# Performance work log

Hardware: AMD Instinct MI355X
Metric: run time of the kernel (lower is better)

## Reference

```python
import jax, jax.numpy as jnp
from jax import lax

D_MODEL = 4096
BATCH = 1
SEQ = 16384
DEPTH = 1

MIX_WIDTH = D_MODEL
POOL_WIDTH = D_MODEL // 4
POOL_WINDOWS = (2, 4, 8, 16)
POOL_GROUPS = len(POOL_WINDOWS)
POOL_GROUP_DIM = POOL_WIDTH // POOL_GROUPS
HEAD_DIM = 128
N_HEADS = (MIX_WIDTH - POOL_WIDTH) // HEAD_DIM
N_KV = 4
HPG = N_HEADS // N_KV
KV_WIDTH = N_KV * HEAD_DIM
ROT_DIM = HEAD_DIM // 4
ROPE_THETA = 500000.0
CMP_LEN = 32
CMP_STRIDE = 16
CMP_HIDDEN = 256
SLC_LEN = 64
SLC_TOPK = 16
WIN = 512
Q_BLOCK = 128
D_FF = 11008
CONV_W = 3
PLE_DIM = 256
EPS = 1e-6
NEG = -1e30
BIG = 1e9
OFF_Q = POOL_WIDTH
OFF_KV = OFF_Q + N_HEADS * HEAD_DIM
OFF_G = OFF_KV + 6 * KV_WIDTH
IN_WIDTH = OFF_G + 3 * N_HEADS


def rms_norm(x, w):
    xf = x.astype(jnp.float32)
    y = xf * lax.rsqrt(jnp.mean(xf * xf, axis=-1, keepdims=True) + EPS)
    return (y * w.astype(jnp.float32)).astype(x.dtype)


def rope_partial(x, pos):
    half = ROT_DIM // 2
    inv = ROPE_THETA ** (-jnp.arange(0, ROT_DIM, 2, dtype=jnp.float32) / ROT_DIM)
    ang = pos.astype(jnp.float32)[..., None] * inv
    cos = jnp.cos(ang)[:, :, None, :].astype(x.dtype)
    sin = jnp.sin(ang)[:, :, None, :].astype(x.dtype)
    x1 = x[..., :half]
    x2 = x[..., half:ROT_DIM]
    return jnp.concatenate([x1 * cos - x2 * sin, x2 * cos + x1 * sin, x[..., ROT_DIM:]], axis=-1)


def masked_softmax(s, mask):
    s = jnp.where(mask, s.astype(jnp.float32), NEG)
    return jax.nn.softmax(s, axis=-1) * mask.astype(jnp.float32)


def pool_mixer(u, w_pool, scale):
    B, S, _ = u.shape
    ug = u.reshape(B, S, POOL_GROUPS, POOL_GROUP_DIM).astype(jnp.float32)
    t1 = jnp.arange(1, S + 1, dtype=jnp.float32)
    outs = []
    for gi, w in enumerate(POOL_WINDOWS):
        ch = ug[:, :, gi]
        c = jnp.cumsum(ch, axis=1)
        prev = jnp.pad(c, ((0, 0), (w, 0), (0, 0)))[:, :S]
        cnt = jnp.minimum(t1, float(w))[None, :, None]
        outs.append((c - prev) / cnt - ch)
    m = jnp.stack(outs, axis=2).astype(u.dtype)
    y = jnp.einsum("bsgc,gcd->bsgd", m, w_pool).reshape(B, S, POOL_WIDTH)
    return y * scale


def compress_blocks(kv, pos_emb, w1, w2):
    B, S = kv.shape[:2]
    n_cmp = (S - CMP_LEN) // CMP_STRIDE + 1
    idx = jnp.arange(n_cmp)[:, None] * CMP_STRIDE + jnp.arange(CMP_LEN)[None, :]
    blocks = kv[:, idx] + pos_emb[None, None, :, None, :]
    blocks = blocks.transpose(0, 1, 3, 2, 4).reshape(B, n_cmp, N_KV, CMP_LEN * HEAD_DIM)
    return jax.nn.gelu(blocks @ w1) @ w2


def nsa_attention(q, k_cmp, v_cmp, k_slc, v_slc, k_win, v_win, gates):
    B, S = q.shape[:2]
    n_cmp = k_cmp.shape[1]
    n_slc = S // SLC_LEN
    topk = min(SLC_TOPK, n_slc)
    r = SLC_LEN // CMP_STRIDE
    c = CMP_LEN // CMP_STRIDE
    scale = HEAD_DIM ** -0.5
    cmp_end = jnp.arange(n_cmp) * CMP_STRIDE + CMP_LEN - 1
    kb = k_slc.reshape(B, n_slc, SLC_LEN, N_KV, HEAD_DIM).transpose(0, 3, 1, 2, 4)
    vb = v_slc.reshape(B, n_slc, SLC_LEN, N_KV, HEAD_DIM).transpose(0, 3, 1, 2, 4)
    kw = jnp.pad(k_win, ((0, 0), (WIN, 0), (0, 0), (0, 0)))
    vw = jnp.pad(v_win, ((0, 0), (WIN, 0), (0, 0), (0, 0)))
    bi = jnp.arange(B)[:, None, None, None]
    gi = jnp.arange(N_KV)[None, :, None, None]
    blk_ids = jnp.arange(n_slc)
    pad_imp = r * n_slc + 4 - n_cmp

    def block(qb):
        s0 = qb * Q_BLOCK
        t = s0 + jnp.arange(Q_BLOCK)
        qx = lax.dynamic_slice_in_dim(q, s0, Q_BLOCK, axis=1).reshape(B, Q_BLOCK, N_KV, HPG, HEAD_DIM)
        s_c = jnp.einsum("bqghd,bngd->bghqn", qx, k_cmp) * scale
        p_c = masked_softmax(s_c, cmp_end[None, :] <= t[:, None])
        o_c = jnp.einsum("bghqn,bngd->bqghd", p_c.astype(v_cmp.dtype), v_cmp)
        imp = jnp.pad(p_c.sum(axis=2), ((0, 0), (0, 0), (0, 0), (0, pad_imp)))
        imp_slc = jnp.zeros(imp.shape[:3] + (n_slc,), jnp.float32)
        for m in range(r):
            for n in range(c):
                o = m + n
                imp_slc = imp_slc + imp[..., o:o + r * n_slc:r]
        cur = (t // SLC_LEN)[:, None]
        jj = blk_ids[None, :]
        forced = (jj == 0) | (jj == cur) | (jj == cur - 1)
        sel = jnp.where(jj > cur, NEG, jnp.where(forced, BIG, imp_slc))
        _, idx = lax.top_k(sel, topk)
        ks = kb[bi, gi, idx].reshape(B, N_KV, Q_BLOCK, topk * SLC_LEN, HEAD_DIM)
        vs = vb[bi, gi, idx].reshape(B, N_KV, Q_BLOCK, topk * SLC_LEN, HEAD_DIM)
        kpos = (idx[..., None] * SLC_LEN + jnp.arange(SLC_LEN)).reshape(B, N_KV, 1, Q_BLOCK, topk * SLC_LEN)
        s_s = jnp.einsum("bqghd,bgqkd->bghqk", qx, ks) * scale
        p_s = masked_softmax(s_s, kpos <= t[None, None, None, :, None])
        o_s = jnp.einsum("bghqk,bgqkd->bqghd", p_s.astype(vs.dtype), vs)
        kband = lax.dynamic_slice_in_dim(kw, s0, WIN + Q_BLOCK, axis=1)
        vband = lax.dynamic_slice_in_dim(vw, s0, WIN + Q_BLOCK, axis=1)
        kp = s0 - WIN + jnp.arange(WIN + Q_BLOCK)
        m_w = (kp[None, :] <= t[:, None]) & (kp[None, :] > t[:, None] - WIN) & (kp[None, :] >= 0)
        s_w = jnp.einsum("bqghd,bkgd->bghqk", qx, kband) * scale
        p_w = masked_softmax(s_w, m_w)
        o_w = jnp.einsum("bghqk,bkgd->bqghd", p_w.astype(vband.dtype), vband)
        g = lax.dynamic_slice_in_dim(gates, s0, Q_BLOCK, axis=1)
        shp = (B, Q_BLOCK, N_HEADS, HEAD_DIM)
        out = (g[..., 0:1] * o_c.reshape(shp) + g[..., 1:2] * o_s.reshape(shp)
               + g[..., 2:3] * o_w.reshape(shp))
        return out.reshape(B, Q_BLOCK, N_HEADS * HEAD_DIM)

    out = lax.map(block, jnp.arange(S // Q_BLOCK))
    return out.transpose(1, 0, 2, 3).reshape(B, S, N_HEADS * HEAD_DIM)


def causal_dwconv(a, w, b):
    S = a.shape[1]
    ap = jnp.pad(a, ((0, 0), (CONV_W - 1, 0), (0, 0)))
    y = b
    for k in range(CONV_W):
        y = y + ap[:, k:k + S] * w[k]
    return y


def setup_inputs(seed: int = 0) -> dict:
    key = jax.random.key(seed)
    ks = jax.random.split(key, 32)

    def nrm(k, shape, s):
        return jax.random.normal(k, shape, jnp.float32) * s

    def gain(k, shape):
        return 1.0 + 0.02 * jax.random.normal(k, shape, jnp.float32)

    L = DEPTH
    return {
        "x": nrm(ks[0], (BATCH, SEQ, D_MODEL), 1.0),
        "p": nrm(ks[1], (DEPTH, BATCH, SEQ, PLE_DIM), 1.0),
        "positions": jnp.broadcast_to(jnp.arange(SEQ, dtype=jnp.int32)[None, :], (BATCH, SEQ)),
        "norm1_w": gain(ks[2], (L, D_MODEL)),
        "w_in": nrm(ks[3], (L, D_MODEL, IN_WIDTH), D_MODEL ** -0.5),
        "w_pool": nrm(ks[4], (L, POOL_GROUPS, POOL_GROUP_DIM, POOL_GROUP_DIM), POOL_GROUP_DIM ** -0.5),
        "pool_scale": gain(ks[5], (L, POOL_WIDTH)),
        "q_norm_w": gain(ks[6], (L, HEAD_DIM)),
        "k_norm_cmp_w": gain(ks[7], (L, HEAD_DIM)),
        "k_norm_slc_w": gain(ks[8], (L, HEAD_DIM)),
        "k_norm_win_w": gain(ks[9], (L, HEAD_DIM)),
        "cmp_pos_k": nrm(ks[10], (L, CMP_LEN, HEAD_DIM), 0.02),
        "cmp_pos_v": nrm(ks[11], (L, CMP_LEN, HEAD_DIM), 0.02),
        "cmp_k_w1": nrm(ks[12], (L, CMP_LEN * HEAD_DIM, CMP_HIDDEN), (CMP_LEN * HEAD_DIM) ** -0.5),
        "cmp_k_w2": nrm(ks[13], (L, CMP_HIDDEN, HEAD_DIM), CMP_HIDDEN ** -0.5),
        "cmp_v_w1": nrm(ks[14], (L, CMP_LEN * HEAD_DIM, CMP_HIDDEN), (CMP_LEN * HEAD_DIM) ** -0.5),
        "cmp_v_w2": nrm(ks[15], (L, CMP_HIDDEN, HEAD_DIM), CMP_HIDDEN ** -0.5),
        "w_o": nrm(ks[16], (L, MIX_WIDTH, D_MODEL), MIX_WIDTH ** -0.5),
        "norm2_w": gain(ks[17], (L, D_MODEL)),
        "w_ffn_in": nrm(ks[18], (L, D_MODEL, 2 * D_FF), D_MODEL ** -0.5),
        "conv_w": nrm(ks[19], (L, CONV_W, D_FF), CONV_W ** -0.5),
        "conv_b": nrm(ks[20], (L, D_FF), 0.01),
        "w_ffn_out": nrm(ks[21], (L, D_FF, D_MODEL), D_FF ** -0.5),
        "w_ple_proj": nrm(ks[22], (L, PLE_DIM, D_MODEL), PLE_DIM ** -0.5),
        "ple_norm_w": gain(ks[23], (L, D_MODEL)),
        "ple_gate_norm_w": gain(ks[24], (L, D_MODEL)),
        "w_ple_gate": nrm(ks[25], (L, D_MODEL, D_MODEL), D_MODEL ** -0.5),
    }


def reference(x, p, positions, norm1_w, w_in, w_pool, pool_scale, q_norm_w, k_norm_cmp_w, k_norm_slc_w,
              k_norm_win_w, cmp_pos_k, cmp_pos_v, cmp_k_w1, cmp_k_w2, cmp_v_w1, cmp_v_w2, w_o, norm2_w,
              w_ffn_in, conv_w, conv_b, w_ffn_out, w_ple_proj, ple_norm_w, ple_gate_norm_w, w_ple_gate):
    B, S, _ = x.shape
    n_cmp = (S - CMP_LEN) // CMP_STRIDE + 1
    cmp_end = jnp.arange(n_cmp) * CMP_STRIDE + CMP_LEN - 1
    pos_cmp = positions[:, cmp_end]
    h = x
    for i in range(DEPTH):
        xn = rms_norm(h, norm1_w[i])
        z = xn @ w_in[i]

        def kv(j):
            return z[..., OFF_KV + j * KV_WIDTH:OFF_KV + (j + 1) * KV_WIDTH].reshape(B, S, N_KV, HEAD_DIM)

        u = z[..., :POOL_WIDTH]
        q = z[..., OFF_Q:OFF_KV].reshape(B, S, N_HEADS, HEAD_DIM)
        q = rope_partial(rms_norm(q, q_norm_w[i]), positions)
        kc = compress_blocks(kv(0), cmp_pos_k[i], cmp_k_w1[i], cmp_k_w2[i])
        kc = rope_partial(rms_norm(kc, k_norm_cmp_w[i]), pos_cmp)
        vc = compress_blocks(kv(1), cmp_pos_v[i], cmp_v_w1[i], cmp_v_w2[i])
        k_s = rope_partial(rms_norm(kv(2), k_norm_slc_w[i]), positions)
        v_s = kv(3)
        k_w = rope_partial(rms_norm(kv(4), k_norm_win_w[i]), positions)
        v_w = kv(5)
        gates = jax.nn.sigmoid(z[..., OFF_G:].astype(jnp.float32)).astype(x.dtype).reshape(B, S, N_HEADS, 3)
        o_attn = nsa_attention(q, kc, vc, k_s, v_s, k_w, v_w, gates)
        o_pool = pool_mixer(u, w_pool[i], pool_scale[i])
        h = h + jnp.concatenate([o_pool, o_attn], axis=-1) @ w_o[i]
        hn = rms_norm(h, norm2_w[i])
        ab = hn @ w_ffn_in[i]
        a = causal_dwconv(ab[..., :D_FF], conv_w[i], conv_b[i])
        h = h + (jax.nn.silu(a) * ab[..., D_FF:]) @ w_ffn_out[i]
        e = rms_norm(p[i] @ w_ple_proj[i], ple_norm_w[i])
        g = jax.nn.sigmoid(rms_norm(h, ple_gate_norm_w[i]) @ w_ple_gate[i])
        h = h + e * g
    return h
```

## Files before the change

### kernel.hip

```cpp
#include <hip/hip_runtime.h>
#include <cstdio>
#include <cstdint>

#ifndef PROBE_DBL
#define PROBE_DBL 0
#endif
#define REP(k) _Pragma("unroll") for (int rep_ = 0; rep_ < 1 + ((PROBE_DBL >> (k)) & 1); ++rep_)
#ifndef MK_ONE_LAUNCH
#define MK_ONE_LAUNCH 1
#endif

#define LAS __attribute__((address_space(3)))
typedef unsigned short bf16_t;
typedef short bf16x8 __attribute__((ext_vector_type(8)));
typedef short s16x4 __attribute__((ext_vector_type(4)));
typedef float f32x2 __attribute__((ext_vector_type(2)));
typedef float f32x4 __attribute__((ext_vector_type(4)));
typedef float f32x16 __attribute__((ext_vector_type(16)));
typedef unsigned u32x2 __attribute__((ext_vector_type(2)));
typedef unsigned u32x4 __attribute__((ext_vector_type(4)));

constexpr int S_ = 16384, DM = 4096, INW = 7240, LDZ = 7424, POOLW = 1024, NH = 24, NKV = 4, HPG = 6, HD = 128;
constexpr int OFF_Q = 1024, OFF_KV = 4096, OFF_G = 7168, DFF = 11008, NFI = 22016, PLE = 256, NGATE = 72;
constexpr int ZROWS = S_ + 64, XNROWS = S_ + 256, CHUNK = 8192;
constexpr float EPS = 1e-6f;
constexpr float SM_C = 0.08838834764831845f * 1.4426950408889634f;
constexpr int NWAVES = 8, NTHREADS = 512;

constexpr size_t al256(size_t x) { return (x + 255) / 256 * 256; }
constexpr size_t WS_CTL   = 0;
constexpr size_t CTL_BYTES = 262144;
constexpr size_t WS_SSQ1 = WS_CTL + 65536, WS_SSQ2 = WS_CTL + 131072;
constexpr size_t WS_WIN   = WS_CTL + CTL_BYTES;
constexpr size_t WS_WO    = WS_WIN + al256((size_t)LDZ * DM * 2);
constexpr size_t WS_WFI   = WS_WO + al256((size_t)DM * DM * 2);
constexpr size_t WS_WFO   = WS_WFI + al256((size_t)NFI * DM * 2);
constexpr size_t WS_WG    = WS_WFO + al256((size_t)DM * DFF * 2);
constexpr size_t WS_WPLE  = WS_WG + al256((size_t)DM * DM * 2);
constexpr size_t WS_WPOOL = WS_WPLE + al256((size_t)DM * PLE * 2);
constexpr size_t WS_WC1K  = WS_WPOOL + al256((size_t)1024 * 256 * 2);
constexpr size_t WS_WC1V  = WS_WC1K + al256((size_t)256 * 4096 * 2);
constexpr size_t WS_COS   = WS_WC1V + al256((size_t)256 * 4096 * 2);
constexpr size_t WS_SIN   = WS_COS + al256((size_t)S_ * 16 * 4);
constexpr size_t WS_TAB   = WS_SIN + al256((size_t)S_ * 16 * 4);
constexpr size_t WS_XNP   = WS_TAB + 4096;
constexpr size_t WS_XN    = WS_XNP + (size_t)2 * DM * 2;
constexpr size_t WS_PB    = WS_XN + al256((size_t)XNROWS * DM * 2);
constexpr size_t WS_R     = WS_PB + al256((size_t)S_ * PLE * 2);
constexpr size_t WS_Z     = WS_R;
constexpr size_t WS_M     = WS_Z + al256((size_t)ZROWS * LDZ * 2);
constexpr size_t WS_G     = WS_M + al256((size_t)S_ * POOLW * 2);
constexpr size_t WS_H1    = WS_G + al256((size_t)S_ * NGATE * 4);
constexpr size_t WS_KC    = WS_H1 + al256((size_t)8192 * 256 * 4);
constexpr size_t WS_VC    = WS_KC + al256((size_t)4 * 1024 * 128 * 2);
constexpr size_t WS_L     = WS_VC + al256((size_t)4 * 1024 * 128 * 2);
constexpr size_t WS_OACC  = WS_L + al256((size_t)S_ * NH * 4);
constexpr size_t WS_IMPP  = WS_OACC + al256((size_t)S_ * 3072 * 4);
constexpr size_t WS_IMPF  = WS_IMPP + al256((size_t)S_ * 4 * 256 * 4);
constexpr size_t WS_BM    = WS_IMPF + al256((size_t)S_ * 4 * 256 * 4);
constexpr size_t WS_MIX   = WS_BM + al256((size_t)S_ * 4 * 8 * 4);
constexpr size_t WS_END_A = WS_MIX + al256((size_t)S_ * DM * 2);
constexpr size_t WS_ERAW  = WS_R;
constexpr size_t WS_ACT   = WS_ERAW + al256((size_t)S_ * DM * 2);
constexpr size_t WS_ERSTD = WS_ACT + al256((size_t)S_ * DFF * 2);
constexpr size_t WS_END_B = WS_ERSTD + al256((size_t)S_ * 4);
// ... 114 lines not shown
    __device__ __forceinline__ const char* a_base(const Unit& u) const { return A + (size_t)u.pm * 256 * lda * 2; }
    __device__ __forceinline__ const char* b_base(const Unit& u) const { return B + (size_t)u.pn * 256 * ldb * 2; }
    __device__ __forceinline__ size_t kpairA() const { return 256; }
};
struct GPool {
    const char* A; const char* B; unsigned lda, ldb; int nt;
    __device__ __forceinline__ const char* a_base(const Unit& u) const { return A + (size_t)u.pm * 256 * lda * 2 + (size_t)u.pn * 512; }
    __device__ __forceinline__ const char* b_base(const Unit& u) const { return B + (size_t)u.pn * 256 * ldb * 2; }
    __device__ __forceinline__ size_t kpairA() const { return 256; }
};
struct GCmp {
    const char* Z; const char* Bk; const char* Bv; unsigned lda, ldb; int nt;
    __device__ __forceinline__ const char* a_base(const Unit& u) const { const int which = u.pm >> 4, g = (u.pm >> 2) & 3, rt = u.pm & 3;
        return Z + (size_t)(OFF_KV + which * 512 + g * 128) * 2 + (size_t)rt * 256 * lda * 2; }
    __device__ __forceinline__ const char* b_base(const Unit& u) const { return (u.pm >> 4) ? Bv : Bk; }
    __device__ __forceinline__ size_t kpairA() const { return (size_t)LDZ * 2; }
};

struct EpiBf16 {
    static constexpr bool PERM = true;
    bf16_t* O; int ldc;
    __device__ __forceinline__ void operator()(const f32x4 (&acc)[2][2][4][2], const Unit& u, int wr, int wc, int fr, int fq) const {
        const int row0 = u.pm * BM + wr * 64 + fr, col0 = u.pn * BM + wc * 32 + 8 * fq;
#pragma unroll
        for (int ai = 0; ai < 2; ++ai)
#pragma unroll
            for (int m = 0; m < 4; ++m) { bf16_t* rowp = O + (size_t)(row0 + ai * HALF + m * 16) * ldc + col0;
#pragma unroll
                for (int bj = 0; bj < 2; ++bj) { const f32x4 v0 = acc[ai][bj][m][0], v1 = acc[ai][bj][m][1];
                    u32x4 w; w.x = cvt_pk_bf16(v0[0], v0[1]); w.y = cvt_pk_bf16(v0[2], v0[3]); w.z = cvt_pk_bf16(v1[0], v1[1]); w.w = cvt_pk_bf16(v1[2], v1[3]);
                    *(u32x4*)(rowp + bj * HALF) = w; } }
    }
};
struct EpiBf16Scale {
    static constexpr bool PERM = true;
    bf16_t* O; int ldc; const float* colscale;
    __device__ __forceinline__ void operator()(const f32x4 (&acc)[2][2][4][2], const Unit& u, int wr, int wc, int fr, int fq) const {
        const int row0 = u.pm * BM + wr * 64 + fr, col0 = u.pn * BM + wc * 32 + 8 * fq;
#pragma unroll
        for (int bj = 0; bj < 2; ++bj) { const f32x4 s0 = *(const f32x4*)(colscale + col0 + bj * HALF), s1 = *(const f32x4*)(colscale + col0 + bj * HALF + 4);
#pragma unroll
            for (int ai = 0; ai < 2; ++ai)
#pragma unroll
                for (int m = 0; m < 4; ++m) { bf16_t* rowp = O + (size_t)(row0 + ai * HALF + m * 16) * ldc + col0;
                    const f32x4 v0 = acc[ai][bj][m][0] * s0, v1 = acc[ai][bj][m][1] * s1;
                    u32x4 w; w.x = cvt_pk_bf16(v0[0], v0[1]); w.y = cvt_pk_bf16(v0[2], v0[3]); w.z = cvt_pk_bf16(v1[0], v1[1]); w.w = cvt_pk_bf16(v1[2], v1[3]);
                    *(u32x4*)(rowp + bj * HALF) = w; } }
    }
};
struct EpiResF32 {
    static constexpr bool PERM = false;
    const float* base; float* C; int ldc; int row_off;
    __device__ __forceinline__ void operator()(const f32x4 (&acc)[2][2][4][2], const Unit& u, int wr, int wc, int fr, int fq) const {
        const int row0 = u.pm * BM + wr * 64 + fr + row_off, col0 = u.pn * BM + wc * 32 + 4 * fq;
#pragma unroll
        for (int ai = 0; ai < 2; ++ai)
#pragma unroll
            for (int m = 0; m < 4; ++m) { const size_t off = (size_t)(row0 + ai * HALF + m * 16) * ldc + col0;
#pragma unroll
                for (int bj = 0; bj < 2; ++bj)
#pragma unroll
                    for (int n = 0; n < 2; ++n) { const f32x4 b = *(const f32x4*)(base + off + bj * HALF + n * 16); *(f32x4*)(C + off + bj * HALF + n * 16) = b + acc[ai][bj][m][n]; }
                asm volatile("" ::: "memory"); }
    }
};
struct EpiResNorm {
// ... 48 lines not shown
#pragma unroll
                for (int bj = 0; bj < 2; ++bj)
#pragma unroll
                    for (int n = 0; n < 2; ++n) { f32x4 v = acc[ai][bj][m][n] + bvv[bj][n];
#pragma unroll
                        for (int j = 0; j < 4; ++j) { const float xx = v[j], uu = 0.7978845608028654f * (xx + 0.044715f * xx * xx * xx); const float th = 1.0f - 2.0f / (1.0f + __expf(2.0f * uu)); v[j] = 0.5f * xx * (1.0f + th); }
                        *(f32x4*)(rowp + bj * HALF + n * 16) = v; } }
    }
};
struct EpiGate {
    static constexpr bool PERM = false;
    float* C; const bf16_t* eraw; const float* erstd; const float* pw; const float* ssq; int ldc;
    __device__ __forceinline__ void operator()(const f32x4 (&acc)[2][2][4][2], const Unit& u, int wr, int wc, int fr, int fq) const {
        const int row0 = u.pm * BM + wr * 64 + fr, col0 = u.pn * BM + wc * 32 + 4 * fq;
        f32x4 wv[2][2];
#pragma unroll
        for (int bj = 0; bj < 2; ++bj)
#pragma unroll
            for (int n = 0; n < 2; ++n) wv[bj][n] = *(const f32x4*)(pw + col0 + bj * HALF + n * 16);
        f32x4 bv[2][2][2]; u32x2 ev[2][2][2]; float rsv[2], rgv[2];
#pragma unroll
        for (int bj = 0; bj < 2; ++bj)
#pragma unroll
            for (int n = 0; n < 2; ++n) { bv[0][bj][n] = *(const f32x4*)(C + (size_t)row0 * ldc + col0 + bj * HALF + n * 16); ev[0][bj][n] = *(const u32x2*)(eraw + (size_t)row0 * ldc + col0 + bj * HALF + n * 16); }
        rsv[0] = erstd[row0]; rgv[0] = ssq[row0];
#pragma unroll
        for (int rg = 0; rg < 8; ++rg) { const int ai = rg >> 2, m = rg & 3; const int row = row0 + ai * HALF + m * 16; const size_t off = (size_t)row * ldc + col0;
            if (rg < 7) { const int ai2 = (rg + 1) >> 2, m2 = (rg + 1) & 3; const int row2 = row0 + ai2 * HALF + m2 * 16; const size_t off2 = (size_t)row2 * ldc + col0;
#pragma unroll
                for (int bj = 0; bj < 2; ++bj)
#pragma unroll
                    for (int n = 0; n < 2; ++n) { bv[(rg + 1) & 1][bj][n] = *(const f32x4*)(C + off2 + bj * HALF + n * 16); ev[(rg + 1) & 1][bj][n] = *(const u32x2*)(eraw + off2 + bj * HALF + n * 16); }
                rsv[(rg + 1) & 1] = erstd[row2]; rgv[(rg + 1) & 1] = ssq[row2]; }
            const float rs = rsv[rg & 1], rg_ = rsqrtf(rgv[rg & 1] * (1.0f / DM) + EPS);
#pragma unroll
            for (int bj = 0; bj < 2; ++bj)
#pragma unroll
                for (int n = 0; n < 2; ++n) { const f32x4 b = bv[rg & 1][bj][n]; const u32x2 e = ev[rg & 1][bj][n]; const f32x4 a = acc[ai][bj][m][n]; f32x4 o;
                    o[0] = b[0] + bf_lo(e.x) * rs * wv[bj][n][0] * sigmoidf_(a[0] * rg_); o[1] = b[1] + bf_hi(e.x) * rs * wv[bj][n][1] * sigmoidf_(a[1] * rg_);
                    o[2] = b[2] + bf_lo(e.y) * rs * wv[bj][n][2] * sigmoidf_(a[2] * rg_); o[3] = b[3] + bf_hi(e.y) * rs * wv[bj][n][3] * sigmoidf_(a[3] * rg_);
                    *(f32x4*)(C + off + bj * HALF + n * 16) = o; }
        }
    }
};
struct GFfn {
    const char* A; const char* B; unsigned lda, ldb; int nt;
    __device__ __forceinline__ const char* a_base(const Unit& u) const { return A + ((long)u.pm * 254 - 2) * (long)lda * 2; }
    __device__ __forceinline__ const char* b_base(const Unit& u) const { return B + (size_t)u.pn * 256 * ldb * 2; }
    __device__ __forceinline__ size_t kpairA() const { return 256; }
};
template <int CTRL> __device__ __forceinline__ float dpp_f(float v) { return __int_as_float(__builtin_amdgcn_update_dpp(0, __float_as_int(v), CTRL, 0xf, 0xf, false)); }
struct EpiFfn {
    static constexpr bool PERM = true;
    bf16_t* ACT; const float* cw; const float* cb; LAS float* X; const float* ssq;
    __device__ __forceinline__ void operator()(const f32x4 (&acc)[2][2][4][2], const Unit& u, int wr, int wc, int fr, int fq) const {
        const int colw = wc * 32 + 8 * fq;
        float rsv[2][4];
#pragma unroll
        for (int ai = 0; ai < 2; ++ai)
#pragma unroll
            for (int m = 0; m < 4; ++m) { const long t = (long)u.pm * 254 - 2 + ai * HALF + wr * 64 + m * 16 + fr; rsv[ai][m] = (t >= 0 && t < S_) ? rsqrtf(ssq[t] * (1.0f / DM) + EPS) : 0.f; }
        if (fr >= 14) {
#pragma unroll
            for (int ai = 0; ai < 2; ++ai)
#pragma unroll
                for (int n = 0; n < 2; ++n) *(LAS f32x4*)(X + ((2 * ai + wr) * 2 + (fr - 14)) * 128 + colw + 4 * n) = acc[ai][0][3][n] * rsv[ai][3];
        }
// ... 223 lines not shown
    const int hq = MODE == MODE_SLC ? g * HPG + r32 % 6 : g * HPG + hp * 2 + (r32 >> 4);
    const int tlast = MODE == MODE_SLC ? ((t0 + 39) < S_ ? (t0 + 39) : S_ - 1) : t0 + 127;
    const bf16_t* Kb; const bf16_t* Vb; long ldk;
    if (MODE == MODE_CMP) { Kb = a.KC + (size_t)g * 1024 * HD; Vb = a.VC + (size_t)g * 1024 * HD; ldk = HD; }
    else if (MODE == MODE_WIN) { Kb = a.Z + OFF_KV + 4 * 512 + g * HD; Vb = a.Z + OFF_KV + 5 * 512 + g * HD; ldk = LDZ; }
    else { Kb = a.Z + OFF_KV + 2 * 512 + g * HD; Vb = a.Z + OFF_KV + 3 * 512 + g * HD; ldk = LDZ; }
    int j0, j1;
    if (MODE == MODE_CMP) { j0 = 0; j1 = (((t0 + 127 - 31) >> 4) >> 6) + 1; }
    else if (MODE == MODE_WIN) { j0 = (t0 - 511) > 0 ? ((t0 - 511) >> 6) : 0; j1 = ((t0 + 127) >> 6) + 1; }
    else { j0 = 0; j1 = (tlast >> 6) + 1; }
    int klo, khi;
    if (MODE == MODE_CMP) { klo = 0; khi = tq >= 31 ? ((tq - 31) >> 4) : -1; }
    else if (MODE == MODE_WIN) { klo = tq - 511; khi = tq; }
    else { klo = 0; khi = rvalid ? tq : -1; }
    float negBC = -a.TAB[512 + (MODE == MODE_CMP ? 0 : (MODE == MODE_SLC ? 1 : 2))];
    bf16x8 qr[8];
    { const bf16_t* Qw = a.Z + (size_t)tq * LDZ + OFF_Q + hq * HD + hi * 8;
#pragma unroll
      for (int d0 = 0; d0 < 8; ++d0) qr[d0] = *reinterpret_cast<const bf16x8*>(Qw + d0 * 16); }
    f32x16 o[4] = {}; float lsum = 0.f;
    unsigned soK[2], soV[2];
#pragma unroll
    for (int i = 0; i < 2; ++i) { const int p = (wid + 8 * i) * 64 + lane;
        { const int row = p >> 4, c = (p & 15) ^ (row & 7); soK[i] = (unsigned)(row * ldk + c * 8) * 2u; }
        { const int sub = p >> 5, within = p & 31, kk = (sub >> 2) * 8 + (within >> 2), c = (sub & 3) * 32 + (within & 3) * 8, k = (kk & ~0xC) | ((kk & 4) << 1) | ((kk & 8) >> 1);
          soV[i] = (unsigned)(k * ldk + c) * 2u; } }
    const int vb0 = (int)(uintptr_t)(LAS char*)ldsL + 16384 + v_rd_base(lane);
#define ISSUE(jt) do { const int _b = ((jt) - j0) & 3; const char* _kp = (const char*)Kb + (size_t)(jt) * KVBLK * ldk * 2; const char* _vp = (const char*)Vb + (size_t)(jt) * KVBLK * ldk * 2; \
    _Pragma("unroll") for (int _i = 0; _i < 2; ++_i) { \
        __builtin_amdgcn_global_load_lds((const unsigned*)(_kp + soK[_i]), (LAS unsigned*)(ldsL + _b * 32768 + (wid + 8 * _i) * 1024), 16, 0, 0); \
        __builtin_amdgcn_global_load_lds((const unsigned*)(_vp + soV[_i]), (LAS unsigned*)(ldsL + _b * 32768 + 16384 + (wid + 8 * _i) * 1024), 16, 0, 0); } } while (0)
    unsigned bmw = 0u;
    if (MODE == MODE_SLC) bmw = a.BM[((size_t)tq * 4 + g) * 8];
    asm volatile("s_waitcnt vmcnt(0) lgkmcnt(0)" : "+v"(bmw), "+v"(negBC), "+v"(qr[0]), "+v"(qr[1]), "+v"(qr[2]), "+v"(qr[3]), "+v"(qr[4]), "+v"(qr[5]), "+v"(qr[6]), "+v"(qr[7]) :: "memory");
    __builtin_amdgcn_s_barrier();
    asm volatile("" ::: "memory");
    ISSUE(j0); if (j0 + 1 < j1) ISSUE(j0 + 1); if (j0 + 2 < j1) ISSUE(j0 + 2);
    for (int j = j0; j < j1; ++j) {
        const int buf = (j - j0) & 3;
        if (j + 2 < j1) asm volatile("s_waitcnt vmcnt(8)" ::: "memory"); else if (j + 1 < j1) asm volatile("s_waitcnt vmcnt(4)" ::: "memory"); else asm volatile("s_waitcnt vmcnt(0)" ::: "memory");
        __builtin_amdgcn_s_barrier();
        asm volatile("" ::: "memory");
        if (j + 3 < j1) ISSUE(j + 3);
        int lhi = khi;
        if (MODE == MODE_SLC) { if (!((bmw >> (j & 31)) & 1u)) lhi = -1; }
        const int kb = j * KVBLK;
        const bool l_any = (kb + 63 >= klo) && (kb <= lhi);
        const bool l_full = (kb >= klo) && (kb + 63 <= lhi);
        if (__any(l_any)) {
            f32x16 p0, p1;
            qkt(p0, p1, lds + buf * 32768, qr, r32, hi);
            const bool uni = __all(l_full || !l_any);
            const float off = (uni && !l_any) ? -1.0e30f : negBC;
#pragma unroll
            for (int r = 0; r < 16; ++r) p0[r] = __builtin_amdgcn_exp2f(fmaf(p0[r], SM_C, off));
            if (!uni) {
#pragma unroll
                for (int r = 0; r < 16; ++r) { const int k0i = kb + crow(r, hi); p0[r] = (k0i >= klo && k0i <= lhi) ? p0[r] : 0.f; } }
            float ps = 0.f;
#pragma unroll
            for (int r = 0; r < 16; ++r) ps += p0[r];
            bf16x8 pa0, pa1, pa2, pa3; pack_half(p0, pa0, pa1);
            pv_half<0, true>(o, vb0 + buf * 32768, pa0, pa1, p1, off);
            if (!uni) {
#pragma unroll
                for (int r = 0; r < 16; ++r) { const int k1i = kb + 32 + crow(r, hi); p1[r] = (k1i >= klo && k1i <= lhi) ? p1[r] : 0.f; } }
#pragma unroll
            for (int r = 0; r < 16; ++r) ps += p1[r];
            lsum += ps;
            pack_half(p1, pa2, pa3);
// ... 206 lines not shown
    convT(P.w_ple_gate, DM, DM, W.Wg, DM, tile, bid, nb);
    convT(P.w_ple_proj, PLE, DM, W.Wple, PLE, tile, bid, nb);
    for (int g = 0; g < 4; ++g) convT(P.w_pool + (size_t)g * 65536, 256, 256, W.Wpool + (size_t)g * 65536, 256, tile, bid, nb);
    convT(P.cmp_k_w1, 4096, 256, W.Wc1k, 4096, tile, bid, nb);
    convT(P.cmp_v_w1, 4096, 256, W.Wc1v, 4096, tile, bid, nb);
    for (size_t i = gt; i < (size_t)S_ * PLE / 8; i += ntot) { const f32x4 a = *(const f32x4*)(P.p + i * 8), b = *(const f32x4*)(P.p + i * 8 + 4);
        u32x4 w; w.x = cvt_pk_bf16(a[0], a[1]); w.y = cvt_pk_bf16(a[2], a[3]); w.z = cvt_pk_bf16(b[0], b[1]); w.w = cvt_pk_bf16(b[2], b[3]); *(u32x4*)(W.PB + i * 8) = w; }
    for (size_t i = gt; i < (size_t)S_ * 16; i += ntot) { const int t = (int)(i >> 4), fi = (int)(i & 15);
        const float inv = exp2f(-(float)fi * (18.931568569324174f / 16.0f)); const float ang = (float)P.positions[t] * inv;
        const double ad = (double)ang; const double kk = rint(ad * 0.15915494309189535); const float rf = (float)(ad - kk * 6.283185307179586);
        W.COS[i] = __cosf(rf); W.SIN[i] = __sinf(rf); }
    for (int o = gw; o < 512; o += nw) { const int which = o >> 8, j = o & 255; const float* pe = which ? P.cmp_pos_v : P.cmp_pos_k; const float* w1 = which ? P.cmp_v_w1 : P.cmp_k_w1;
        float s = 0.f; for (int r = lane; r < 4096; r += 64) s += pe[r] * w1[(size_t)r * 256 + j];
        s = wave_sum(s); if (lane == 0) W.TAB[o] = s; }
    if (gw == 0) { float mq = fmaxf(fabsf(P.q_norm_w[lane]), fabsf(P.q_norm_w[lane + 64])); mq = wave_max(mq);
        float mc = wave_max(fmaxf(fabsf(P.k_norm_cmp_w[lane]), fabsf(P.k_norm_cmp_w[lane + 64])));
        float ms = wave_max(fmaxf(fabsf(P.k_norm_slc_w[lane]), fabsf(P.k_norm_slc_w[lane + 64])));
        float mw = wave_max(fmaxf(fabsf(P.k_norm_win_w[lane]), fabsf(P.k_norm_win_w[lane + 64])));
        const float c = 11.313708498984761f * 1.4426950408889634f * mq * 1.01f;
        if (lane == 0) { W.TAB[512] = c * mc; W.TAB[513] = c * ms; W.TAB[514] = c * mw; } }
}

__device__ __forceinline__ void phase_postz(const Params& P, const Ptrs& W, int gw, int nw) {
    const int tid = threadIdx.x, lane = tid & 63;
    const f32x2 wq = *(const f32x2*)(P.q_norm_w + 2 * lane), wks = *(const f32x2*)(P.k_norm_slc_w + 2 * lane), wkw = *(const f32x2*)(P.k_norm_win_w + 2 * lane);
    for (int t = gw; t < S_; t += nw) {
        bf16_t* zr = W.Z + (size_t)t * LDZ;
        float cs0 = 0.f, cs1 = 0.f, sn0 = 0.f, sn1 = 0.f;
        if (lane < 16) { const int i0 = (2 * lane) & 15; cs0 = W.COS[t * 16 + i0]; cs1 = W.COS[t * 16 + i0 + 1]; sn0 = W.SIN[t * 16 + i0]; sn1 = W.SIN[t * 16 + i0 + 1]; }
        unsigned uv[32];
#pragma unroll
        for (int v = 0; v < 32; ++v) { const int col = v < 24 ? OFF_Q + v * HD : (v < 28 ? OFF_KV + 2 * 512 + (v - 24) * HD : OFF_KV + 4 * 512 + (v - 28) * HD);
            uv[v] = *((const unsigned*)(zr + col) + lane); }
        float gz0 = bf2f(zr[OFF_G + lane]), gz1 = lane < NGATE - 64 ? bf2f(zr[OFF_G + 64 + lane]) : 0.f;
#pragma unroll
        for (int v = 0; v < 32; ++v) {
            const f32x2 ww = v < 24 ? wq : (v < 28 ? wks : wkw);
            const unsigned u = uv[v]; const float x0 = bf_lo(u), x1 = bf_hi(u);
            const float ss = wave_sum(x0 * x0 + x1 * x1);
            const float rstd = rsqrtf(ss * (1.0f / HD) + EPS);
            float y0 = x0 * rstd * ww[0], y1 = x1 * rstd * ww[1];
            const float p0 = __shfl_xor(y0, 8), p1 = __shfl_xor(y1, 8);
            if (lane < 8) { y0 = y0 * cs0 - p0 * sn0; y1 = y1 * cs1 - p1 * sn1; }
            else if (lane < 16) { y0 = y0 * cs0 + p0 * sn0; y1 = y1 * cs1 + p1 * sn1; }
            uv[v] = cvt_pk_bf16(y0, y1);
        }
        {
            const int gi = lane >> 4, wlen = 2 << gi, c0 = lane * 16; const int cnt = (t + 1) < wlen ? (t + 1) : wlen;
            float s[16];
#pragma unroll
            for (int i = 0; i < 16; ++i) s[i] = 0.f;
            float cur[16];
            for (int i = 0; i < cnt; ++i) { const u32x4 a = *(const u32x4*)(W.Z + (size_t)(t - i) * LDZ + c0), b = *(const u32x4*)(W.Z + (size_t)(t - i) * LDZ + c0 + 8);
                const float e[16] = {bf_lo(a.x), bf_hi(a.x), bf_lo(a.y), bf_hi(a.y), bf_lo(a.z), bf_hi(a.z), bf_lo(a.w), bf_hi(a.w), bf_lo(b.x), bf_hi(b.x), bf_lo(b.y), bf_hi(b.y), bf_lo(b.z), bf_hi(b.z), bf_lo(b.w), bf_hi(b.w)};
#pragma unroll
                for (int q = 0; q < 16; ++q) { s[q] += e[q]; if (i == 0) cur[q] = e[q]; } }
            const float rc = 1.0f / (float)cnt;
            u32x4 o0, o1;
            o0.x = cvt_pk_bf16(s[0] * rc - cur[0], s[1] * rc - cur[1]); o0.y = cvt_pk_bf16(s[2] * rc - cur[2], s[3] * rc - cur[3]);
            o0.z = cvt_pk_bf16(s[4] * rc - cur[4], s[5] * rc - cur[5]); o0.w = cvt_pk_bf16(s[6] * rc - cur[6], s[7] * rc - cur[7]);
            o1.x = cvt_pk_bf16(s[8] * rc - cur[8], s[9] * rc - cur[9]); o1.y = cvt_pk_bf16(s[10] * rc - cur[10], s[11] * rc - cur[11]);
            o1.z = cvt_pk_bf16(s[12] * rc - cur[12], s[13] * rc - cur[13]); o1.w = cvt_pk_bf16(s[14] * rc - cur[14], s[15] * rc - cur[15]);
            *(u32x4*)(W.M + (size_t)t * POOLW + c0) = o0; *(u32x4*)(W.M + (size_t)t * POOLW + c0 + 8) = o1;
        }
#pragma unroll
        for (int v = 0; v < 32; ++v) { const int col = v < 24 ? OFF_Q + v * HD : (v < 28 ? OFF_KV + 2 * 512 + (v - 24) * HD : OFF_KV + 4 * 512 + (v - 28) * HD);
            *((unsigned*)(zr + col) + lane) = uv[v]; }
        W.G[(size_t)t * NGATE + lane] = sigmoidf_(gz0); if (lane < NGATE - 64) W.G[(size_t)t * NGATE + 64 + lane] = sigmoidf_(gz1);
    }
}

__device__ __forceinline__ void phase_cmpfin(const Params& P, const Ptrs& W) {
    const int tid = threadIdx.x, lane = tid & 63, gw = blockIdx.x * NWAVES + (tid >> 6), nw = gridDim.x * NWAVES;
    const f32x2 wk = *(const f32x2*)(P.k_norm_cmp_w + 2 * lane);
    for (int task = gw; task < 8192; task += nw) {
        const int tk = __builtin_amdgcn_readfirstlane(task);
        const int which = tk >> 12, g = (tk >> 10) & 3, n = tk & 1023;
        bf16_t* dst = (which ? W.VC : W.KC) + ((size_t)g * 1024 + n) * HD;
        if (n == 1023) { ((unsigned*)dst)[lane] = 0u; continue; }
        const float* h = W.H1 + (size_t)tk * 256; const float* w2 = which ? P.cmp_v_w2 : P.cmp_k_w2;
        float a0 = 0.f, a1 = 0.f;
        for (int j = 0; j < 256; ++j) { const float hj = h[j]; const f32x2 wv = *(const f32x2*)(w2 + j * HD + 2 * lane); a0 += hj * wv[0]; a1 += hj * wv[1]; }
        if (which == 0) {
            const float ss = wave_sum(a0 * a0 + a1 * a1); const float rstd = rsqrtf(ss * (1.0f / HD) + EPS);
            a0 = a0 * rstd * wk[0]; a1 = a1 * rstd * wk[1];
            const int tp = 16 * n + 31; const float p0 = __shfl_xor(a0, 8), p1 = __shfl_xor(a1, 8);
            if (lane < 16) { const int i0 = (2 * lane) & 15; const float cs0 = W.COS[tp * 16 + i0], cs1 = W.COS[tp * 16 + i0 + 1], sn0 = W.SIN[tp * 16 + i0], sn1 = W.SIN[tp * 16 + i0 + 1];
                if (lane < 8) { a0 = a0 * cs0 - p0 * sn0; a1 = a1 * cs1 - p1 * sn1; } else { a0 = a0 * cs0 + p0 * sn0; a1 = a1 * cs1 + p1 * sn1; } }
        }
        ((unsigned*)dst)[lane] = cvt_pk_bf16(a0, a1);
    }
}

__device__ __forceinline__ void phase_erstd(const Ptrs& W) {
    const int tid = threadIdx.x, lane = tid & 63, gw = blockIdx.x * NWAVES + (tid >> 6), nw = gridDim.x * NWAVES;
    u32x4 a[8], an[8];
    if (gw < S_) { const u32x4* sp = (const u32x4*)(W.ERAW + (size_t)gw * DM);
#pragma unroll
        for (int i = 0; i < 8; ++i) a[i] = sp[lane + 64 * i]; }
    for (int row = gw; row < S_; row += nw) {
        const int nr = row + nw < S_ ? row + nw : row;
// ... 27 lines not shown
    W.Win = (bf16_t*)(ws + WS_WIN); W.Wo = (bf16_t*)(ws + WS_WO); W.Wfi = (bf16_t*)(ws + WS_WFI); W.Wfo = (bf16_t*)(ws + WS_WFO); W.Wg = (bf16_t*)(ws + WS_WG);
    W.Wple = (bf16_t*)(ws + WS_WPLE); W.Wpool = (bf16_t*)(ws + WS_WPOOL); W.Wc1k = (bf16_t*)(ws + WS_WC1K); W.Wc1v = (bf16_t*)(ws + WS_WC1V);
    W.XN = (bf16_t*)(ws + WS_XN); W.PB = (bf16_t*)(ws + WS_PB); W.Z = (bf16_t*)(ws + WS_Z); W.M = (bf16_t*)(ws + WS_M); W.KC = (bf16_t*)(ws + WS_KC); W.VC = (bf16_t*)(ws + WS_VC);
    W.MIX = (bf16_t*)(ws + WS_MIX); W.ACT = (bf16_t*)(ws + WS_ACT); W.ERAW = (bf16_t*)(ws + WS_ERAW);
    W.COS = (float*)(ws + WS_COS); W.SIN = (float*)(ws + WS_SIN); W.TAB = (float*)(ws + WS_TAB); W.G = (float*)(ws + WS_G); W.H1 = (float*)(ws + WS_H1); W.L = (float*)(ws + WS_L);
    W.OACC = (float*)(ws + WS_OACC); W.IMPP = (float*)(ws + WS_IMPP); W.IMPF = (float*)(ws + WS_IMPF); W.ERSTD = (float*)(ws + WS_ERSTD); W.BM = (unsigned*)(ws + WS_BM);
    return W;
}
__global__ void __launch_bounds__(NTHREADS, 2) fwd(Params Punused) {
    extern __shared__ __attribute__((aligned(16))) unsigned char lds_raw[];
    LAS unsigned char* lds = (LAS unsigned char*)lds_raw;
    const int tid = threadIdx.x;
    const int G = gridDim.x, bid = blockIdx.x;
    const int gw = bid * NWAVES + (tid >> 6), nw = G * NWAVES;

    if (tid < 16) ((LAS unsigned*)(lds + LDS_MISC))[tid] = 0u;
    __syncthreads();
    int lo, hi; XcdBarrier bar;
    { const Params P = kargs(); lo = P.ph_lo; hi = P.ph_hi;
      bar.bar = (unsigned*)(P.ws + WS_CTL); bar.x = 0; bar.st = (volatile LAS unsigned*)(lds + LDS_MISC);
      if (hi - lo > 1) bar = xcd_barrier_post((unsigned*)(P.ws + WS_CTL), (volatile LAS unsigned*)(lds + LDS_MISC)); }
#ifdef PH_MASK
#define IN(k) (((PH_MASK >> (k)) & 1) && lo <= (k) && (k) < hi)
#else
#define IN(k) (lo <= (k) && (k) < hi)
#endif
#define SEAM(k) do { if (IN(k) && IN((k) + 1)) xcd_barrier(bar); } while (0)
#define PHASE_VARS const Params P = kargs(); const Ptrs W = mkptrs(P.ws); (void)W;
#define ATT_ARGS att::AttnArgs AA{W.Z, W.KC, W.VC, W.G, W.L, W.OACC, W.MIX, W.BM, W.TAB};

    if (IN(0)) { PHASE_VARS REP(0) { phase_prologue(P, W, lds); } SEAM(0); }
    if (IN(1)) {
        PHASE_VARS
        pg8::GStd g{(const char*)W.XN, (const char*)W.Win, DM, DM, DM / 64}; pg8::StaticOrder S; S.init(S_ / 256, LDZ / 256, G, bid);
        pg8::EpiBf16 E{W.Z, LDZ};
        REP(1) { pg8::gemm_phase(lds, g, S, E); } SEAM(1);
    }
    if (IN(2)) {
        PHASE_VARS
        if (G > 64) {
            if (bid < 32) { pg8::GCmp g{(const char*)W.Z, (const char*)W.Wc1k, (const char*)W.Wc1v, 16 * LDZ, 4096, 64}; pg8::StaticOrder S; S.init(32, 1, 32, bid);
                pg8::EpiCmpGelu E{W.H1, W.TAB}; pg8::gemm_phase(lds, g, S, E); }
            else phase_postz(P, W, (bid - 32) * NWAVES + (tid >> 6), (G - 32) * NWAVES);
        } else {
            { pg8::GCmp g{(const char*)W.Z, (const char*)W.Wc1k, (const char*)W.Wc1v, 16 * LDZ, 4096, 64}; pg8::StaticOrder S; S.init(32, 1, G, bid);
              pg8::EpiCmpGelu E{W.H1, W.TAB}; pg8::gemm_phase(lds, g, S, E); }
            phase_postz(P, W, gw, nw);
        }
        SEAM(2);
    }
    if (IN(3)) {
        PHASE_VARS
        phase_cmpfin(P, W);
        { pg8::GPool g{(const char*)W.M, (const char*)W.Wpool, POOLW, 256, 4}; pg8::StaticOrder S; S.init(S_ / 256, 4, G, bid);
          pg8::EpiBf16Scale E{W.MIX, DM, P.pool_scale}; pg8::gemm_phase(lds, g, S, E); }
        SEAM(3);
    }
    if (IN(4)) {
        PHASE_VARS ATT_ARGS
        REP(4)
        for (int base = 0, rnd = 0; base < 1536; base += G, ++rnd) {
            int qt, g, hp;
            if (G == 256) { const int x = bid & 7, r = bid >> 3, qp = (rnd / 3) ? 63 - r : r; if (rnd >= 6) break; g = x & 3; qt = 2 * qp + (x >> 2); hp = rnd % 3; }
            else { const int Lu = base + ((rnd & 1) ? G - 1 - bid : bid); if (Lu >= 1536) continue; qt = Lu / 12; const int rem = Lu % 12; g = rem / 3; hp = rem % 3; }
            att::attn_unit<att::MODE_CMP>(AA, (LAS char*)lds, qt, g, hp);
            asm volatile("s_waitcnt vmcnt(0)" ::: "memory");
            att::attn_unit<att::MODE_WIN>(AA, (LAS char*)lds, qt, g, hp); }
        SEAM(4);
    }
    if (IN(5)) {
        PHASE_VARS ATT_ARGS
        for (int k = gw, r = 0; k < 4096; k += nw, ++r) { const int hiT = (r + 1) * nw < 4096 ? (r + 1) * nw : 4096;
            const int task = (r & 1) ? hiT - 1 - (k - r * nw) : k;
            att::imp_task(AA, W.IMPP, W.IMPF, task >> 2, task & 3);
            asm volatile("s_waitcnt vmcnt(0)" ::: "memory");
            { const int tb = (task >> 2) * 16, gg = task & 3; f32x4 pp, ff, pn, fn;
              att::topk_load(W.IMPP, W.IMPF, tb, gg, pp, ff);
              for (int q = 0; q < 16; ++q) { att::topk_load(W.IMPP, W.IMPF, tb + (q < 15 ? q + 1 : q), gg, pn, fn); att::topk_task(pp, ff, W.BM, tb + q, gg); pp = pn; ff = fn; } } }
        SEAM(5);
    }
    if (IN(6)) {
        PHASE_VARS ATT_ARGS
        REP(6)
        for (int base = 0, rnd = 0; base < 1640 + G; base += G, ++rnd) {
            int ut, g;
            if (G == 256) { const int x = bid & 7, r = bid >> 3, k = rnd * 32 + ((rnd & 1) ? 31 - r : r); if (k >= 205) break; g = x & 3; ut = 409 - (2 * k + (x >> 2)); }
            else { const int Lu = base + ((rnd & 1) ? G - 1 - bid : bid); if (Lu >= 1640) continue; ut = 409 - Lu / 4; g = Lu % 4; }
            att::attn_unit<att::MODE_SLC>(AA, (LAS char*)lds, ut, g, 0); }
        SEAM(6);
    }
    if (IN(7)) {
        PHASE_VARS
        { pg8::GStd g{(const char*)W.MIX, (const char*)W.Wo, DM, DM, DM / 64}; pg8::StaticOrder S; S.init(S_ / 256, DM / 256, G, bid);
          pg8::EpiResNorm E{P.x, P.out, W.XN, P.norm2_w, (float*)(P.ws + WS_SSQ1), DM}; pg8::gemm_phase(lds, g, S, E); }
        { pg8::GStd g{(const char*)W.PB, (const char*)W.Wple, PLE, PLE, PLE / 64}; pg8::StaticOrder S; S.init(S_ / 256, DM / 256, G, bid);
          pg8::EpiBf16 E{W.ERAW, DM}; pg8::gemm_phase(lds, g, S, E); }
        SEAM(7);
    }
    if (IN(8)) {
        PHASE_VARS
        phase_erstd(W);
        pg8::GFfn g{(const char*)W.XN, (const char*)W.Wfi, DM, DM, DM / 64}; pg8::StaticOrder S; S.init(65, DFF / 128, G, bid);
        pg8::EpiFfn E{W.ACT, P.conv_w, P.conv_b, (LAS float*)(lds + LDS_XCH), (const float*)(P.ws + WS_SSQ1)}; REP(8) { pg8::gemm_phase(lds, g, S, E); } SEAM(8);
    }
    if (IN(9)) {
        PHASE_VARS
        pg8::GStd g{(const char*)W.ACT, (const char*)W.Wfo, DFF, DFF, DFF / 64}; pg8::StaticOrder S; S.init(S_ / 256, DM / 256, G, bid);
        pg8::EpiResNorm E{P.out, P.out, W.XN, P.ple_gate_norm_w, (float*)(P.ws + WS_SSQ2), DM}; pg8::gemm_phase(lds, g, S, E); SEAM(9);
    }
    if (IN(10)) {
        PHASE_VARS
        pg8::GStd g{(const char*)W.XN, (const char*)W.Wg, DM, DM, DM / 64}; pg8::StaticOrder S; S.init(S_ / 256, DM / 256, G, bid);
        pg8::EpiGate E{P.out, W.ERAW, W.ERSTD, P.ple_norm_w, (const float*)(P.ws + WS_SSQ2), DM}; pg8::gemm_phase(lds, g, S, E);
    }
#undef IN
#undef SEAM
}

extern "C" void kernel_launch(void* const* d_in, const int* in_sizes, int n_in, void* d_out, int out_size, void* d_ws, size_t ws_size, hipStream_t stream) {
    static int grid = 0;
    if (grid == 0) {
        if (n_in != 27 || in_sizes[0] != S_ * DM || out_size != S_ * DM || ws_size < WS_NEED) {
            fprintf(stderr, "kernel_launch: unexpected shapes (n_in %d, in0 %d, out %d, ws %zu < %zu); nothing launched\n", n_in, n_in > 0 ? in_sizes[0] : -1, out_size, ws_size, (size_t)WS_NEED); grid = -1; return; }
        int dev = 0, cus = 0, per_cu = 0;
        if (hipGetDevice(&dev) != hipSuccess || hipDeviceGetAttribute(&cus, hipDeviceAttributeMultiprocessorCount, dev) != hipSuccess) { grid = -1; return; }
        if (hipFuncSetAttribute((const void*)fwd, hipFuncAttributeMaxDynamicSharedMemorySize, LDS_BYTES) != hipSuccess) { fprintf(stderr, "kernel_launch: hipFuncSetAttribute failed\n"); grid = -1; return; }
        if (hipOccupancyMaxActiveBlocksPerMultiprocessor(&per_cu, (const void*)fwd, NTHREADS, LDS_BYTES) != hipSuccess || per_cu < 1) { fprintf(stderr, "kernel_launch: occupancy query says %d\n", per_cu); (void)hipGetLastError(); }
        grid = cus > 256 ? 256 : cus;
    }
    if (grid < 0) return;
    (void)hipMemsetAsync((char*)d_ws + WS_CTL, 0, CTL_BYTES, stream);
    Params P{};
    const float** fp = (const float**)&P;
    P.x = (const float*)d_in[0]; P.p = (const float*)d_in[1]; P.positions = (const int*)d_in[2]; P.norm1_w = (const float*)d_in[3]; P.w_in = (const float*)d_in[4];
    P.w_pool = (const float*)d_in[5]; P.pool_scale = (const float*)d_in[6]; P.q_norm_w = (const float*)d_in[7]; P.k_norm_cmp_w = (const float*)d_in[8];
    P.k_norm_slc_w = (const float*)d_in[9]; P.k_norm_win_w = (const float*)d_in[10]; P.cmp_pos_k = (const float*)d_in[11]; P.cmp_pos_v = (const float*)d_in[12];
    P.cmp_k_w1 = (const float*)d_in[13]; P.cmp_k_w2 = (const float*)d_in[14]; P.cmp_v_w1 = (const float*)d_in[15]; P.cmp_v_w2 = (const float*)d_in[16];
    P.w_o = (const float*)d_in[17]; P.norm2_w = (const float*)d_in[18]; P.w_ffn_in = (const float*)d_in[19]; P.conv_w = (const float*)d_in[20]; P.conv_b = (const float*)d_in[21];
    P.w_ffn_out = (const float*)d_in[22]; P.w_ple_proj = (const float*)d_in[23]; P.ple_norm_w = (const float*)d_in[24]; P.ple_gate_norm_w = (const float*)d_in[25]; P.w_ple_gate = (const float*)d_in[26];
    (void)fp;
    P.out = (float*)d_out; P.ws = (unsigned char*)d_ws;
#if MK_ONE_LAUNCH
    P.ph_lo = 0; P.ph_hi = N_PHASES;
    hipLaunchKernelGGL(fwd, dim3(grid), dim3(NTHREADS), LDS_BYTES, stream, P);
#else
    for (int ph = 0; ph < N_PHASES; ++ph) { P.ph_lo = ph; P.ph_hi = ph + 1; hipLaunchKernelGGL(fwd, dim3(grid), dim3(NTHREADS), LDS_BYTES, stream, P); }
// ... 5 lines not shown
```

Before: 7.959 ms.

## Split gate-column GEMM, fuse PLE sum-of-squares, and start attention loads earlier

The main input-projection GEMM now stops before the gate columns. Those 72 gate columns are computed in a separate small GEMM that runs alongside the compression phase, and the sigmoid over them moves to a grid-stride loop in phase 3. The PLE projection epilogue now accumulates per-row sums of squares with atomics, so the separate erstd pass is dropped and the gate epilogue computes the rsqrt itself. In attention, the first K/V tile load is issued before waiting on the Q and bitmask loads, to overlap their latency. The costs are extra atomics and a padded 256-wide tile for a 72-column GEMM, and atomic accumulation makes the sums order-nondeterministic.

```diff
diff --git a/kernel.hip b/kernel.hip
--- a/kernel.hip
+++ b/kernel.hip
@@ -30,7 +30,7 @@
 constexpr size_t al256(size_t x) { return (x + 255) / 256 * 256; }
 constexpr size_t WS_CTL   = 0;
 constexpr size_t CTL_BYTES = 262144;
-constexpr size_t WS_SSQ1 = WS_CTL + 65536, WS_SSQ2 = WS_CTL + 131072;
+constexpr size_t WS_SSQ1 = WS_CTL + 65536, WS_SSQ2 = WS_CTL + 131072, WS_SSQ3 = WS_CTL + 196608;
 constexpr size_t WS_WIN   = WS_CTL + CTL_BYTES;
 constexpr size_t WS_WO    = WS_WIN + al256((size_t)LDZ * DM * 2);
 constexpr size_t WS_WFI   = WS_WO + al256((size_t)DM * DM * 2);
@@ -211,6 +211,24 @@
                     *(u32x4*)(rowp + bj * HALF) = w; } }
     }
 };
+struct EpiBf16Ssq {
+    static constexpr bool PERM = true;
+    bf16_t* O; int ldc; float* ssq;
+    __device__ __forceinline__ void operator()(const f32x4 (&acc)[2][2][4][2], const Unit& u, int wr, int wc, int fr, int fq) const {
+        const int row0 = u.pm * BM + wr * 64 + fr, col0 = u.pn * BM + wc * 32 + 8 * fq;
+#pragma unroll
+        for (int ai = 0; ai < 2; ++ai)
+#pragma unroll
+            for (int m = 0; m < 4; ++m) { const int row = row0 + ai * HALF + m * 16; bf16_t* rowp = O + (size_t)row * ldc + col0; float s = 0.f;
+#pragma unroll
+                for (int bj = 0; bj < 2; ++bj) { const f32x4 v0 = acc[ai][bj][m][0], v1 = acc[ai][bj][m][1];
+                    s += v0[0] * v0[0] + v0[1] * v0[1] + v0[2] * v0[2] + v0[3] * v0[3] + v1[0] * v1[0] + v1[1] * v1[1] + v1[2] * v1[2] + v1[3] * v1[3];
+                    u32x4 w; w.x = cvt_pk_bf16(v0[0], v0[1]); w.y = cvt_pk_bf16(v0[2], v0[3]); w.z = cvt_pk_bf16(v1[0], v1[1]); w.w = cvt_pk_bf16(v1[2], v1[3]);
+                    *(u32x4*)(rowp + bj * HALF) = w; }
+                s += __shfl_xor(s, 16); s += __shfl_xor(s, 32);
+                if (fq == 0) unsafeAtomicAdd(ssq + row, s); }
+    }
+};
 struct EpiBf16Scale {
     static constexpr bool PERM = true;
     bf16_t* O; int ldc; const float* colscale;
@@ -325,7 +343,7 @@
 #pragma unroll
                     for (int n = 0; n < 2; ++n) { bv[(rg + 1) & 1][bj][n] = *(const f32x4*)(C + off2 + bj * HALF + n * 16); ev[(rg + 1) & 1][bj][n] = *(const u32x2*)(eraw + off2 + bj * HALF + n * 16); }
                 rsv[(rg + 1) & 1] = erstd[row2]; rgv[(rg + 1) & 1] = ssq[row2]; }
-            const float rs = rsv[rg & 1], rg_ = rsqrtf(rgv[rg & 1] * (1.0f / DM) + EPS);
+            const float rs = rsqrtf(rsv[rg & 1] * (1.0f / DM) + EPS), rg_ = rsqrtf(rgv[rg & 1] * (1.0f / DM) + EPS);
 #pragma unroll
             for (int bj = 0; bj < 2; ++bj)
 #pragma unroll
@@ -615,10 +633,12 @@
         __builtin_amdgcn_global_load_lds((const unsigned*)(_vp + soV[_i]), (LAS unsigned*)(ldsL + _b * 32768 + 16384 + (wid + 8 * _i) * 1024), 16, 0, 0); } } while (0)
     unsigned bmw = 0u;
     if (MODE == MODE_SLC) bmw = a.BM[((size_t)tq * 4 + g) * 8];
-    asm volatile("s_waitcnt vmcnt(0) lgkmcnt(0)" : "+v"(bmw), "+v"(negBC), "+v"(qr[0]), "+v"(qr[1]), "+v"(qr[2]), "+v"(qr[3]), "+v"(qr[4]), "+v"(qr[5]), "+v"(qr[6]), "+v"(qr[7]) :: "memory");
+    asm volatile("s_waitcnt lgkmcnt(0)" ::: "memory");
     __builtin_amdgcn_s_barrier();
     asm volatile("" ::: "memory");
-    ISSUE(j0); if (j0 + 1 < j1) ISSUE(j0 + 1); if (j0 + 2 < j1) ISSUE(j0 + 2);
+    ISSUE(j0);
+    asm volatile("s_waitcnt vmcnt(4) lgkmcnt(0)" : "+v"(bmw), "+v"(negBC), "+v"(qr[0]), "+v"(qr[1]), "+v"(qr[2]), "+v"(qr[3]), "+v"(qr[4]), "+v"(qr[5]), "+v"(qr[6]), "+v"(qr[7]) :: "memory");
+    if (j0 + 1 < j1) ISSUE(j0 + 1); if (j0 + 2 < j1) ISSUE(j0 + 2);
     for (int j = j0; j < j1; ++j) {
         const int buf = (j - j0) & 3;
         if (j + 2 < j1) asm volatile("s_waitcnt vmcnt(8)" ::: "memory"); else if (j + 1 < j1) asm volatile("s_waitcnt vmcnt(4)" ::: "memory"); else asm volatile("s_waitcnt vmcnt(0)" ::: "memory");
@@ -891,7 +911,6 @@
 #pragma unroll
         for (int v = 0; v < 32; ++v) { const int col = v < 24 ? OFF_Q + v * HD : (v < 28 ? OFF_KV + 2 * 512 + (v - 24) * HD : OFF_KV + 4 * 512 + (v - 28) * HD);
             uv[v] = *((const unsigned*)(zr + col) + lane); }
-        float gz0 = bf2f(zr[OFF_G + lane]), gz1 = lane < NGATE - 64 ? bf2f(zr[OFF_G + 64 + lane]) : 0.f;
 #pragma unroll
         for (int v = 0; v < 32; ++v) {
             const f32x2 ww = v < 24 ? wq : (v < 28 ? wks : wkw);
@@ -925,7 +944,7 @@
 #pragma unroll
         for (int v = 0; v < 32; ++v) { const int col = v < 24 ? OFF_Q + v * HD : (v < 28 ? OFF_KV + 2 * 512 + (v - 24) * HD : OFF_KV + 4 * 512 + (v - 28) * HD);
             *((unsigned*)(zr + col) + lane) = uv[v]; }
-        W.G[(size_t)t * NGATE + lane] = sigmoidf_(gz0); if (lane < NGATE - 64) W.G[(size_t)t * NGATE + 64 + lane] = sigmoidf_(gz1);
+
     }
 }
 
@@ -1019,7 +1038,7 @@
     if (IN(0)) { PHASE_VARS REP(0) { phase_prologue(P, W, lds); } SEAM(0); }
     if (IN(1)) {
         PHASE_VARS
-        pg8::GStd g{(const char*)W.XN, (const char*)W.Win, DM, DM, DM / 64}; pg8::StaticOrder S; S.init(S_ / 256, LDZ / 256, G, bid);
+        pg8::GStd g{(const char*)W.XN, (const char*)W.Win, DM, DM, DM / 64}; pg8::StaticOrder S; S.init(S_ / 256, OFF_G / 256, G, bid);
         pg8::EpiBf16 E{W.Z, LDZ};
         REP(1) { pg8::gemm_phase(lds, g, S, E); } SEAM(1);
     }
@@ -1028,8 +1047,13 @@
         if (G > 64) {
             if (bid < 32) { pg8::GCmp g{(const char*)W.Z, (const char*)W.Wc1k, (const char*)W.Wc1v, 16 * LDZ, 4096, 64}; pg8::StaticOrder S; S.init(32, 1, 32, bid);
                 pg8::EpiCmpGelu E{W.H1, W.TAB}; pg8::gemm_phase(lds, g, S, E); }
-            else phase_postz(P, W, (bid - 32) * NWAVES + (tid >> 6), (G - 32) * NWAVES);
+            else if (bid < 96) {
+                pg8::GStd g{(const char*)W.XN, (const char*)(W.Win + (size_t)OFF_G * DM), DM, DM, DM / 64}; pg8::StaticOrder S; S.init(S_ / 256, 1, 64, bid - 32);
+                pg8::EpiBf16 E{W.Z + OFF_G, LDZ}; pg8::gemm_phase(lds, g, S, E); }
+            else phase_postz(P, W, (bid - 96) * NWAVES + (tid >> 6), (G - 96) * NWAVES);
         } else {
+            { pg8::GStd g{(const char*)W.XN, (const char*)(W.Win + (size_t)OFF_G * DM), DM, DM, DM / 64}; pg8::StaticOrder S; S.init(S_ / 256, 1, G, bid);
+              pg8::EpiBf16 E{W.Z + OFF_G, LDZ}; pg8::gemm_phase(lds, g, S, E); }
             { pg8::GCmp g{(const char*)W.Z, (const char*)W.Wc1k, (const char*)W.Wc1v, 16 * LDZ, 4096, 64}; pg8::StaticOrder S; S.init(32, 1, G, bid);
               pg8::EpiCmpGelu E{W.H1, W.TAB}; pg8::gemm_phase(lds, g, S, E); }
             phase_postz(P, W, gw, nw);
@@ -1038,6 +1062,7 @@
     }
     if (IN(3)) {
         PHASE_VARS
+        for (size_t i = (size_t)bid * NTHREADS + tid; i < (size_t)S_ * NGATE; i += (size_t)G * NTHREADS) { const int t = (int)(i / NGATE), c = (int)(i % NGATE); W.G[i] = sigmoidf_(bf2f(W.Z[(size_t)t * LDZ + OFF_G + c])); }
         phase_cmpfin(P, W);
         { pg8::GPool g{(const char*)W.M, (const char*)W.Wpool, POOLW, 256, 4}; pg8::StaticOrder S; S.init(S_ / 256, 4, G, bid);
           pg8::EpiBf16Scale E{W.MIX, DM, P.pool_scale}; pg8::gemm_phase(lds, g, S, E); }
@@ -1081,12 +1106,11 @@
         { pg8::GStd g{(const char*)W.MIX, (const char*)W.Wo, DM, DM, DM / 64}; pg8::StaticOrder S; S.init(S_ / 256, DM / 256, G, bid);
           pg8::EpiResNorm E{P.x, P.out, W.XN, P.norm2_w, (float*)(P.ws + WS_SSQ1), DM}; pg8::gemm_phase(lds, g, S, E); }
         { pg8::GStd g{(const char*)W.PB, (const char*)W.Wple, PLE, PLE, PLE / 64}; pg8::StaticOrder S; S.init(S_ / 256, DM / 256, G, bid);
-          pg8::EpiBf16 E{W.ERAW, DM}; pg8::gemm_phase(lds, g, S, E); }
+          pg8::EpiBf16Ssq E{W.ERAW, DM, (float*)(P.ws + WS_SSQ3)}; pg8::gemm_phase(lds, g, S, E); }
         SEAM(7);
     }
     if (IN(8)) {
         PHASE_VARS
-        phase_erstd(W);
         pg8::GFfn g{(const char*)W.XN, (const char*)W.Wfi, DM, DM, DM / 64}; pg8::StaticOrder S; S.init(65, DFF / 128, G, bid);
         pg8::EpiFfn E{W.ACT, P.conv_w, P.conv_b, (LAS float*)(lds + LDS_XCH), (const float*)(P.ws + WS_SSQ1)}; REP(8) { pg8::gemm_phase(lds, g, S, E); } SEAM(8);
     }
@@ -1098,7 +1122,7 @@
     if (IN(10)) {
         PHASE_VARS
         pg8::GStd g{(const char*)W.XN, (const char*)W.Wg, DM, DM, DM / 64}; pg8::StaticOrder S; S.init(S_ / 256, DM / 256, G, bid);
-        pg8::EpiGate E{P.out, W.ERAW, W.ERSTD, P.ple_norm_w, (const float*)(P.ws + WS_SSQ2), DM}; pg8::gemm_phase(lds, g, S, E);
+        pg8::EpiGate E{P.out, W.ERAW, (const float*)(P.ws + WS_SSQ3), P.ple_norm_w, (const float*)(P.ws + WS_SSQ2), DM}; pg8::gemm_phase(lds, g, S, E);
     }
 #undef IN
 #undef SEAM
```

Measured after the change: 7.906 ms. No clear change (-0.7%).
